# Optimization experiments

Hardware: AMD Instinct MI355X
Metric: run time of the kernel (lower is better)

## Reference

```python
import math, functools
import jax, jax.numpy as jnp
from jax import lax

D_MODEL = 1024
BATCH = 8
SEQ = 2048
DEPTH = 4
DEC_BATCH = 128
DEC_SEQ = 8
PAST_LEN = 8192

HEAD_DIM = 64
ATTN_W = D_MODEL // 2
N_Q_HEADS = ATTN_W // HEAD_DIM
N_KV_HEADS = N_Q_HEADS // 4
Q_GROUP = N_Q_HEADS // N_KV_HEADS
KV_W = N_KV_HEADS * HEAD_DIM
WINDOW = 128
BLOCK = 128
ROT_DIM = HEAD_DIM // 4
ROPE_THETA = 500000.0
SSM_W = D_MODEL - ATTN_W
SSM_GROUP_CH = 16
N_SSM_GROUPS = SSM_W // SSM_GROUP_CH
SSM_STATE = 64
DT_MIN = 1e-3
DT_MAX = 1e-1
MIX_W = ATTN_W + SSM_W
IN_W = ATTN_W + 2 * KV_W + ATTN_W + 2 * SSM_W
SPLIT_IDX = (ATTN_W, ATTN_W + KV_W, ATTN_W + 2 * KV_W, 2 * ATTN_W + 2 * KV_W,
             2 * ATTN_W + 2 * KV_W + SSM_W)
EPS = 1e-6
NEG_INF = -1e30


def rms_norm(x, g):
    xf = x.astype(jnp.float32)
    y = xf * lax.rsqrt(jnp.mean(xf * xf, axis=-1, keepdims=True) + EPS)
    return (y * g.astype(jnp.float32)).astype(x.dtype)


def rope_partial(x, pos):
    half = ROT_DIM // 2
    inv = ROPE_THETA ** (-jnp.arange(half, dtype=jnp.float32) / half)
    ang = pos.astype(jnp.float32)[:, None] * inv[None, :]
    cos = jnp.cos(ang)[:, None, :].astype(x.dtype)
    sin = jnp.sin(ang)[:, None, :].astype(x.dtype)
    x1 = x[..., :half]
    x2 = x[..., half:ROT_DIM]
    return jnp.concatenate([x1 * cos - x2 * sin, x2 * cos + x1 * sin, x[..., ROT_DIM:]], axis=-1)


def sink_attention(q, k, v, mask, sinks):
    s = jnp.einsum('...qhgd,...khd->...hgqk', q, k).astype(jnp.float32) * (HEAD_DIM ** -0.5)
    s = jnp.where(mask, s, NEG_INF)
    sink = sinks.astype(jnp.float32).reshape(N_KV_HEADS, Q_GROUP)[:, :, None, None]
    m = jnp.maximum(jnp.max(s, axis=-1, keepdims=True), sink)
    p = jnp.exp(s - m)
    p = p / (jnp.sum(p, axis=-1, keepdims=True) + jnp.exp(sink - m))
    return jnp.einsum('...hgqk,...khd->...qhgd', p.astype(v.dtype), v)


def attend_prompt(q, k, v, sinks):
    Bn, L = q.shape[0], q.shape[1]
    nb = L // BLOCK
    qb = q.reshape(Bn, nb, BLOCK, N_KV_HEADS, Q_GROUP, HEAD_DIM)
    kb = k.reshape(Bn, nb, BLOCK, N_KV_HEADS, HEAD_DIM)
    vb = v.reshape(Bn, nb, BLOCK, N_KV_HEADS, HEAD_DIM)
    kk = jnp.concatenate([jnp.concatenate([jnp.zeros_like(kb[:, :1]), kb[:, :-1]], axis=1), kb], axis=2)
    vv = jnp.concatenate([jnp.concatenate([jnp.zeros_like(vb[:, :1]), vb[:, :-1]], axis=1), vb], axis=2)
    blk = jnp.arange(nb)[:, None]
    qpos = blk * BLOCK + jnp.arange(BLOCK)[None, :]
    kpos = (blk - 1) * BLOCK + jnp.arange(2 * BLOCK)[None, :]
    diff = qpos[:, :, None] - kpos[:, None, :]
    mask = (diff >= 0) & (diff <= WINDOW) & (kpos[:, None, :] >= 0)
    out = sink_attention(qb, kk, vv, mask[:, None, None], sinks)
    return out.reshape(Bn, L, ATTN_W)


def attend_sample(buf_k, buf_v, q, k, v, sinks):
    Bn, T = q.shape[0], q.shape[1]
    w = buf_k.shape[1]
    kk = jnp.concatenate([buf_k.astype(k.dtype), k], axis=1)
    vv = jnp.concatenate([buf_v.astype(v.dtype), v], axis=1)
    qpos = PAST_LEN + jnp.arange(T)
    kpos = PAST_LEN - w + jnp.arange(w + T)
    diff = qpos[:, None] - kpos[None, :]
    mask = (diff >= 0) & (diff <= WINDOW)
    qg = q.reshape(Bn, T, N_KV_HEADS, Q_GROUP, HEAD_DIM)
    out = sink_attention(qg, kk, vv, mask, sinks)
    return out.reshape(Bn, T, ATTN_W)


def complex_scan_combine(e1, e2):
    a1r, a1i, b1r, b1i = e1
    a2r, a2i, b2r, b2i = e2
    ar = a1r * a2r - a1i * a2i
    ai = a1r * a2i + a1i * a2r
    br = a2r * b1r - a2i * b1i + b2r
    bi = a2r * b1i + a2i * b1r + b2i
    return (ar, ai, br, bi)


def s5_branch(u, h0_re, h0_im, a_re, a_im, log_dt, b_re, b_im, c_re, c_im, d, w_glu, b_glu):
    f32 = jnp.float32
    Bn, L = u.shape[0], u.shape[1]
    uf = u.astype(f32).reshape(Bn, L, N_SSM_GROUPS, SSM_GROUP_CH)
    a_re = a_re.astype(f32)
    a_im = a_im.astype(f32)
    dt = jnp.exp(log_dt.astype(f32))[:, None]
    mag = jnp.exp(a_re * dt)
    abar_re = mag * jnp.cos(a_im * dt)
    abar_im = mag * jnp.sin(a_im * dt)
    den = a_re * a_re + a_im * a_im
    nr = abar_re - 1.0
    coef_re = (nr * a_re + abar_im * a_im) / den
    coef_im = (abar_im * a_re - nr * a_im) / den
    br = b_re.astype(f32)
    bi = b_im.astype(f32)
    bb_re = coef_re[..., None] * br - coef_im[..., None] * bi
    bb_im = coef_re[..., None] * bi + coef_im[..., None] * br
    bu_re = jnp.einsum('gpc,blgc->blgp', bb_re, uf)
    bu_im = jnp.einsum('gpc,blgc->blgp', bb_im, uf)
    a_seq_re = jnp.broadcast_to(abar_re, (1, L, N_SSM_GROUPS, SSM_STATE))
    a_seq_im = jnp.broadcast_to(abar_im, (1, L, N_SSM_GROUPS, SSM_STATE))
    acum_re, acum_im, hz_re, hz_im = lax.associative_scan(
        complex_scan_combine, (a_seq_re, a_seq_im, bu_re, bu_im), axis=1)
    s_re = h0_re.astype(f32)[:, None]
    s_im = h0_im.astype(f32)[:, None]
    h_re = hz_re + acum_re * s_re - acum_im * s_im
    h_im = hz_im + acum_re * s_im + acum_im * s_re
    y = (jnp.einsum('gcp,blgp->blgc', c_re.astype(f32), h_re)
         - jnp.einsum('gcp,blgp->blgc', c_im.astype(f32), h_im)
         + d.astype(f32) * uf)
    y = jax.nn.gelu(y.reshape(Bn, L, SSM_W))
    y = y * jax.nn.sigmoid(y @ w_glu.astype(f32) + b_glu.astype(f32))
    return y.astype(u.dtype), h_re[:, -1].astype(h0_re.dtype), h_im[:, -1].astype(h0_im.dtype)


def decoder_layer(x, c, pos, attend, h0_re, h0_im, norm_g, w_ada, b_ada, w_in, sinks,
                  a_re, a_im, log_dt, b_re, b_im, c_re, c_im, d, w_glu, b_glu, w_out):
    Bn, L = x.shape[0], x.shape[1]
    mod = jax.nn.silu(c) @ w_ada + b_ada
    shift, scale, gate = jnp.split(mod[:, None, :], 3, axis=-1)
    h = rms_norm(x, norm_g) * (1.0 + scale) + shift
    proj = h @ w_in
    q, k, v, za, u, zs = jnp.split(proj, SPLIT_IDX, axis=-1)
    q = rope_partial(q.reshape(Bn, L, N_Q_HEADS, HEAD_DIM), pos)
    k = rope_partial(k.reshape(Bn, L, N_KV_HEADS, HEAD_DIM), pos)
    v = v.reshape(Bn, L, N_KV_HEADS, HEAD_DIM)
    ya = attend(q, k, v, sinks)
    ys, hT_re, hT_im = s5_branch(u, h0_re, h0_im, a_re, a_im, log_dt, b_re, b_im,
                                 c_re, c_im, d, w_glu, b_glu)
    mix = jnp.concatenate([ya * jax.nn.silu(za), ys * jax.nn.silu(zs)], axis=-1)
    x = x + gate * (mix @ w_out)
    return x, k, v, hT_re, hT_im


def setup_inputs(seed: int = 0) -> dict:
    key = jax.random.key(seed)
    ks = jax.random.split(key, 26)
    f32 = jnp.float32
    win_buf = min(WINDOW, PAST_LEN)
    nrm = lambda k, s: jax.random.normal(k, s, f32)
    return {
        "x_prompt": nrm(ks[0], (BATCH, SEQ, D_MODEL)),
        "x_sample": nrm(ks[1], (DEC_BATCH, DEC_SEQ, D_MODEL)),
        "cache_k": nrm(ks[2], (DEPTH, DEC_BATCH, win_buf, N_KV_HEADS, HEAD_DIM)),
        "cache_v": nrm(ks[3], (DEPTH, DEC_BATCH, win_buf, N_KV_HEADS, HEAD_DIM)),
        "state_ssm_re": 0.3 * nrm(ks[4], (DEPTH, DEC_BATCH, N_SSM_GROUPS, SSM_STATE)),
        "state_ssm_im": 0.3 * nrm(ks[5], (DEPTH, DEC_BATCH, N_SSM_GROUPS, SSM_STATE)),
        "c_prompt": nrm(ks[6], (BATCH, D_MODEL)),
        "c_sample": nrm(ks[7], (DEC_BATCH, D_MODEL)),
        "norm_g": 1.0 + 0.05 * nrm(ks[8], (DEPTH, D_MODEL)),
        "w_ada": 0.3 * D_MODEL ** -0.5 * nrm(ks[9], (DEPTH, D_MODEL, 3 * D_MODEL)),
        "b_ada": 0.01 * nrm(ks[10], (DEPTH, 3 * D_MODEL)),
        "w_in": D_MODEL ** -0.5 * nrm(ks[11], (DEPTH, D_MODEL, IN_W)),
        "attn_sinks": 0.5 * nrm(ks[12], (DEPTH, N_Q_HEADS)),
        "ssm_a_re": -0.5 + 0.01 * nrm(ks[13], (DEPTH, N_SSM_GROUPS, SSM_STATE)),
        "ssm_a_im": math.pi * jnp.arange(SSM_STATE, dtype=f32)
                    + 0.01 * nrm(ks[14], (DEPTH, N_SSM_GROUPS, SSM_STATE)),
        "ssm_log_dt": jax.random.uniform(ks[15], (DEPTH, N_SSM_GROUPS), f32,
                                         math.log(DT_MIN), math.log(DT_MAX)),
        "ssm_b_re": (2 * SSM_GROUP_CH) ** -0.5 * nrm(ks[16], (DEPTH, N_SSM_GROUPS, SSM_STATE, SSM_GROUP_CH)),
        "ssm_b_im": (2 * SSM_GROUP_CH) ** -0.5 * nrm(ks[17], (DEPTH, N_SSM_GROUPS, SSM_STATE, SSM_GROUP_CH)),
        "ssm_c_re": SSM_STATE ** -0.5 * nrm(ks[18], (DEPTH, N_SSM_GROUPS, SSM_GROUP_CH, SSM_STATE)),
        "ssm_c_im": SSM_STATE ** -0.5 * nrm(ks[19], (DEPTH, N_SSM_GROUPS, SSM_GROUP_CH, SSM_STATE)),
        "ssm_d": nrm(ks[20], (DEPTH, N_SSM_GROUPS, SSM_GROUP_CH)),
        "w_glu": SSM_W ** -0.5 * nrm(ks[21], (DEPTH, SSM_W, SSM_W)),
        "b_glu": 0.01 * nrm(ks[22], (DEPTH, SSM_W)),
        "w_out": MIX_W ** -0.5 * nrm(ks[23], (DEPTH, MIX_W, D_MODEL)),
        "final_g": 1.0 + 0.05 * nrm(ks[24], (D_MODEL,)),
    }


def reference(x_prompt, x_sample, cache_k, cache_v, state_ssm_re, state_ssm_im, c_prompt, c_sample,
              norm_g, w_ada, b_ada, w_in, attn_sinks, ssm_a_re, ssm_a_im, ssm_log_dt,
              ssm_b_re, ssm_b_im, ssm_c_re, ssm_c_im, ssm_d, w_glu, b_glu, w_out, final_g):
    win_buf = cache_k.shape[2]
    pos_p = jnp.arange(x_prompt.shape[1])
    pos_s = PAST_LEN + jnp.arange(x_sample.shape[1])
    zeros_state = jnp.zeros((x_prompt.shape[0], N_SSM_GROUPS, SSM_STATE), x_prompt.dtype)
    xp, xs = x_prompt, x_sample
    kp_l, vp_l, srp_l, sip_l = [], [], [], []
    ks_l, vs_l, srs_l, sis_l = [], [], [], []
    for l in range(DEPTH):
        params = (norm_g[l], w_ada[l], b_ada[l], w_in[l], attn_sinks[l], ssm_a_re[l], ssm_a_im[l],
                  ssm_log_dt[l], ssm_b_re[l], ssm_b_im[l], ssm_c_re[l], ssm_c_im[l], ssm_d[l],
                  w_glu[l], b_glu[l], w_out[l])
        xp, kp, vp, hr, hi = decoder_layer(xp, c_prompt, pos_p, attend_prompt,
                                           zeros_state, zeros_state, *params)
        kp_l.append(kp[:, -win_buf:])
        vp_l.append(vp[:, -win_buf:])
        srp_l.append(hr)
        sip_l.append(hi)
        att_s = functools.partial(attend_sample, cache_k[l], cache_v[l])
        xs, kn, vn, hr_s, hi_s = decoder_layer(xs, c_sample, pos_s, att_s,
                                               state_ssm_re[l], state_ssm_im[l], *params)
        ks_l.append(jnp.concatenate([cache_k[l].astype(kn.dtype), kn], axis=1)[:, -win_buf:])
        vs_l.append(jnp.concatenate([cache_v[l].astype(vn.dtype), vn], axis=1)[:, -win_buf:])
        srs_l.append(hr_s)
        sis_l.append(hi_s)
    y_prompt = rms_norm(xp, final_g)
    y_sample = rms_norm(xs, final_g)
    new_k_prompt = jnp.stack(kp_l)
    new_v_prompt = jnp.stack(vp_l)
    new_ssm_re_prompt = jnp.stack(srp_l)
    new_ssm_im_prompt = jnp.stack(sip_l)
    new_k_sample = jnp.stack(ks_l)
    new_v_sample = jnp.stack(vs_l)
# ... rest of the reference not shown
```

## Files before the change

### kernel.hip

```cpp
#include <hip/hip_runtime.h>
#include <hip/hip_cooperative_groups.h>
#include <cstdio>
namespace cg = cooperative_groups;


#define USE_XCC_MAP 0
#define REP_PREP 1
#define REP_MOD 1
#define REP_NORM 1
#define REP_INPROJ 1
#define REP_ATTN 1
#define REP_GLU 1
#define REP_OUT0 1
typedef unsigned short u16;
using bf16x8 = __attribute__((ext_vector_type(8))) short;
using s16x4  = __attribute__((ext_vector_type(4))) short;
using f32x4  = __attribute__((ext_vector_type(4))) float;
using f32x16 = __attribute__((ext_vector_type(16))) float;
using u32x2  = __attribute__((ext_vector_type(2))) unsigned;
using u32x4  = __attribute__((ext_vector_type(4))) unsigned;
typedef __bf16 bf16_2 __attribute__((ext_vector_type(2)));
typedef float float_2 __attribute__((ext_vector_type(2)));
#define DI __device__ __forceinline__

constexpr int D = 1024, NB = 8, SEQ = 2048, DEPTH = 4, DB = 128, DS = 8;
constexpr int NTOK_P = NB * SEQ;
constexpr int NTOK = NTOK_P + DB * DS;
constexpr int INW = 2304;
constexpr int NROWS_C = NB + DB;
constexpr int PAST = 8192;
constexpr int TCH = 16;
constexpr int NCH_P = NTOK_P / TCH;
constexpr size_t O_KP = 17825792, O_VP = 18350080, O_SRP = 18874368, O_SIP = 18939904,
                 O_KS = 19005440, O_VS = 27394048, O_SRS = 35782656, O_SIS = 36831232;

struct Params {
  const float *x_prompt, *x_sample, *cache_k, *cache_v, *st_re, *st_im, *c_prompt, *c_sample,
      *norm_g, *w_ada, *b_ada, *w_in, *sinks, *a_re, *a_im, *log_dt, *b_re, *b_im, *c_re, *c_im,
      *ssm_d, *w_glu, *b_glu, *w_out, *final_g;
  float* out;
  char* ws;
  int phase_lo, phase_hi;
};
constexpr size_t al256(size_t x) { return (x + 255) & ~(size_t)255; }
constexpr int LDA = 1088;
constexpr int LDH = 576;
constexpr int LDV = 2112;
constexpr int LDB1 = 320;
constexpr int LDB2 = 448;
constexpr size_t W_WT_IN = 0;
constexpr size_t W_WT_GLU = W_WT_IN + al256((size_t)4 * 2304 * LDA * 2);
constexpr size_t W_WT_OUT = W_WT_GLU + al256((size_t)4 * 512 * LDH * 2);
constexpr size_t W_SC = W_WT_OUT + al256((size_t)4 * 1024 * LDA * 2);
constexpr size_t W_MOD = W_SC + al256((size_t)256 * 1024 * 2);
constexpr size_t W_MIX = W_MOD + al256((size_t)4 * NROWS_C * 3072 * 4);
constexpr size_t W_HN = W_MIX;
constexpr size_t W_WT_ADA = W_MIX;
constexpr size_t W_Q = W_MIX + al256((size_t)NTOK * LDA * 2);
constexpr size_t W_YG = W_Q + al256((size_t)NTOK * LDH * 2);
constexpr size_t W_K = W_YG + al256((size_t)NTOK * LDH * 2);
constexpr size_t W_VT = W_K + al256((size_t)NTOK * 128 * 2);
constexpr size_t W_ZA = W_VT + al256(((size_t)NB * 128 * LDV + (size_t)DB * 128 * 8) * 2);
constexpr size_t W_U = W_ZA + al256((size_t)NTOK * LDH * 2);
constexpr size_t W_ZS = W_U + al256((size_t)NTOK * LDH * 2);
constexpr size_t W_BT1 = W_ZS + al256((size_t)NTOK * LDH * 2);
constexpr size_t W_BT2 = W_BT1 + al256((size_t)128 * 128 * LDB1 * 2);
constexpr size_t W_APOW = W_BT2 + al256((size_t)128 * 256 * LDB2 * 2);
constexpr size_t W_CARRY_P = W_APOW + al256((size_t)128 * 256 * 4);
constexpr size_t W_CARRY_S = W_CARRY_P + al256((size_t)NCH_P * 32 * 128 * 2);
constexpr size_t W_ROPE = W_CARRY_S + al256((size_t)DB * 32 * 128 * 2);
constexpr size_t W_BAR = W_ROPE + al256((size_t)2 * 2056 * 8 * 4);
constexpr size_t W_QUEUE = W_BAR + (size_t)3456 * 4;
constexpr size_t W_TOTAL = W_BAR + al256((size_t)(3456 + 4 * 64) * 4);


DI int TID() { int t = threadIdx.x; asm volatile("" : "+v"(t)); return t; }
DI int BID() { int b = blockIdx.x; asm volatile("" : "+s"(b)); return b; }
DI char* WS(const Params& p) { size_t z = 0; asm volatile("" : "+s"(z)); return p.ws + z; }
DI float* OUTP(const Params& p) { size_t z = 0; asm volatile("" : "+s"(z)); return p.out + z; }

DI unsigned pack2(float a, float b) {
  float_2 f = {a, b};
  bf16_2 r = __builtin_convertvector(f, bf16_2);
  return __builtin_bit_cast(unsigned, r);
}
DI u16 f2bf(float a) { return (u16)(pack2(a, 0.f) & 0xffffu); }
DI float bf2f(u16 v) { return __uint_as_float(((unsigned)v) << 16); }
DI float silu_f(float x) { return x / (1.f + __expf(-x)); }
DI float sigmoid_f(float x) { return 1.f / (1.f + __expf(-x)); }
DI float gelu_tanh(float x) {
  float u = 0.7978845608028654f * (x + 0.044715f * x * x * x);
  return x / (1.f + __expf(-2.f * u));
}
DI const float* xrow_in(const Params& p, int m) {
  return m < NTOK_P ? p.x_prompt + (size_t)m * D : p.x_sample + (size_t)(m - NTOK_P) * D;
}
DI int brow_of(int m) { return m < NTOK_P ? (m >> 11) : NB + ((m - NTOK_P) >> 3); }
template <int MI, class AL, class EP>
DI void gemm_tile(u16* sm, int m0, int n0, int K, AL al, const u16* __restrict__ Bt, int ldb,
                  int bskip_at, int bskip, EP ep) {
  constexpr int BM = 32 * MI;
  u16* As = sm;
  u16* Bs = sm + 2 * BM * 72;
  const int tid = TID(), lane = tid & 63, wid = tid >> 6;
  const int wr = wid >> 1, wc = wid & 1, fr = lane & 15, fq = lane >> 4;
  const int lrow = tid >> 3, lk = (tid & 7) * 8;
  f32x4 acc[MI][4];
#pragma unroll
  for (int m = 0; m < MI; ++m)
#pragma unroll
    for (int n = 0; n < 4; ++n) acc[m][n] = f32x4{0.f, 0.f, 0.f, 0.f};
  bf16x8 pa0[MI], pb0[4], pa1[MI], pb1[4];
  const int nk = K >> 6;
  auto gload = [&](bf16x8* pa, bf16x8* pb, int kt) {
    int k = kt * 64 + lk;
    int kb = k + (k >= bskip_at ? bskip : 0);
#pragma unroll
    for (int i = 0; i < MI; ++i) pa[i] = al(m0 + lrow + 32 * i, k);
#pragma unroll
    for (int i = 0; i < 4; ++i) pb[i] = *(const bf16x8*)(Bt + (size_t)(n0 + lrow + 32 * i) * ldb + kb);
  };
  auto lstore = [&](const bf16x8* pa, const bf16x8* pb, int buf) {
#pragma unroll
    for (int i = 0; i < MI; ++i) *(bf16x8*)(As + buf * BM * 72 + (lrow + 32 * i) * 72 + lk) = pa[i];
#pragma unroll
    for (int i = 0; i < 4; ++i) *(bf16x8*)(Bs + buf * 9216 + (lrow + 32 * i) * 72 + lk) = pb[i];
  };
  auto compute = [&](int cur) {
    const u16* Ac = As + cur * BM * 72 + (wr * MI * 16 + fr) * 72 + fq * 8;
    const u16* Bc = Bs + cur * 9216 + (wc * 64 + fr) * 72 + fq * 8;
    bf16x8 af[2][MI], bv[2][4];
#pragma unroll
    for (int kk = 0; kk < 2; ++kk) {
#pragma unroll
      for (int n = 0; n < 4; ++n) bv[kk][n] = *(const bf16x8*)(Bc + n * 16 * 72 + kk * 32);
#pragma unroll
      for (int m = 0; m < MI; ++m) af[kk][m] = *(const bf16x8*)(Ac + m * 16 * 72 + kk * 32);
    }
    __builtin_amdgcn_sched_barrier(0);
#pragma unroll
    for (int kk = 0; kk < 2; ++kk)
#pragma unroll
      for (int m = 0; m < MI; ++m)
#pragma unroll
        for (int n = 0; n < 4; ++n)
          acc[m][n] = __builtin_amdgcn_mfma_f32_16x16x32_bf16(af[kk][m], bv[kk][n], acc[m][n], 0, 0, 0);
    __builtin_amdgcn_sched_barrier(0);
  };
  gload(pa0, pb0, 0);
  gload(pa1, pb1, 1);
  lstore(pa0, pb0, 0);
  __syncthreads();
  int kt = 0;
  for (; kt + 2 < nk; kt += 2) {
    gload(pa0, pb0, kt + 2);
    compute(0);
    lstore(pa1, pb1, 1);
    __syncthreads();
    gload(pa1, pb1, kt + 3);
    compute(1);
    lstore(pa0, pb0, 0);
    __syncthreads();
  }
  compute(0);
  lstore(pa1, pb1, 1);
  __syncthreads();
  compute(1);
  __syncthreads();
  float* Cs = (float*)sm;
#pragma unroll
  for (int m = 0; m < MI; ++m)
#pragma unroll
    for (int n = 0; n < 4; ++n)
#pragma unroll
      for (int j = 0; j < 4; ++j)
        Cs[(wr * MI * 16 + m * 16 + fq * 4 + j) * 132 + wc * 64 + n * 16 + fr] = acc[m][n][j];
  __syncthreads();
  ep(Cs);
  __syncthreads();
}
template <int BM, class F>
DI void for_chunks(F f) {
  const int tid = TID();
#pragma unroll 2
  for (int it = 0; it < BM / 16; ++it) {
    int idx = tid + 256 * it;
    f(idx >> 4, (idx & 15) * 8);
  }
}
DI void ld8(const float* s, float* v) {
  float4 a = *(const float4*)s, b = *(const float4*)(s + 4);
  v[0] = a.x; v[1] = a.y; v[2] = a.z; v[3] = a.w; v[4] = b.x; v[5] = b.y; v[6] = b.z; v[7] = b.w;
}
DI void st8(float* d, const float* v) {
  *(float4*)d = float4{v[0], v[1], v[2], v[3]};
  *(float4*)(d + 4) = float4{v[4], v[5], v[6], v[7]};
}
DI void st8bf(u16* d, const float* v) {
  u32x4 o = {pack2(v[0], v[1]), pack2(v[2], v[3]), pack2(v[4], v[5]), pack2(v[6], v[7])};
  *(u32x4*)d = o;
}
DI void ld8bf(const u16* s, float* v) {
  u32x4 o = *(const u32x4*)s;
#pragma unroll
  for (int e = 0; e < 4; ++e) { v[2 * e] = __uint_as_float(o[e] << 16); v[2 * e + 1] = __uint_as_float(o[e] & 0xffff0000u); }
}

DI void transpose_tile(float* tl, const float* __restrict__ src, int ldn, u16* __restrict__ dst, int ldk, int kt, int nt) {
  const int tid = TID();
#pragma unroll
  for (int i = 0; i < 4; ++i) {
    int kk = (tid >> 4) + 16 * i, c4 = (tid & 15) * 4;
    float4 v = *(const float4*)(src + (size_t)(kt * 64 + kk) * ldn + nt * 64 + c4);
    tl[kk * 65 + c4 + 0] = v.x; tl[kk * 65 + c4 + 1] = v.y; tl[kk * 65 + c4 + 2] = v.z; tl[kk * 65 + c4 + 3] = v.w;
  }
  __syncthreads();
  {
    int n = tid >> 2, ks = (tid & 3) * 16;
    u32x4 o0, o1;
#pragma unroll
    for (int e = 0; e < 4; ++e) {
      o0[e] = pack2(tl[(ks + 2 * e) * 65 + n], tl[(ks + 2 * e + 1) * 65 + n]);
      o1[e] = pack2(tl[(ks + 8 + 2 * e) * 65 + n], tl[(ks + 8 + 2 * e + 1) * 65 + n]);
    }
    u16* d = dst + (size_t)(nt * 64 + n) * ldk + kt * 64 + ks;
    *(u32x4*)d = o0;
    *(u32x4*)(d + 8) = o1;
  }
  __syncthreads();
}
DI void ssm_tables(const Params& p, float* sm, int lg, int cq) {
  float* pwr = sm;            float* pwi = pwr + 17 * 64;
  float* bbr = pwi + 17 * 64; float* bbi = bbr + 1024;
  float* cr = bbi + 1024;     float* ci = cr + 1024;
  float* Kt = ci + 1024;
  const int tid = TID();
  const float dt = expf(p.log_dt[lg]);
  const float* are = p.a_re + lg * 64;
  const float* aim = p.a_im + lg * 64;
  for (int idx = tid; idx < 17 * 64; idx += 256) {
    int pp = idx & 63, tau = idx >> 6;
    float mag = expf(are[pp] * dt * (float)tau);
    float sn, cs;
    sincosf(aim[pp] * dt * (float)tau, &sn, &cs);
    pwr[idx] = mag * cs; pwi[idx] = mag * sn;
  }
  {
    int pp = tid >> 2, c0 = (tid & 3) * 4;
    float ar = are[pp], ai = aim[pp];
    float x = ar * dt, y = ai * dt;
    float sn, cs, sh, chh;
    sincosf(y, &sn, &cs);
    sincosf(0.5f * y, &sh, &chh);
    float em1 = expm1f(x);
    float nr = em1 * cs - 2.f * sh * sh;
    float ni = (em1 + 1.f) * sn;
    float den = ar * ar + ai * ai;
    float cre = (nr * ar + ni * ai) / den;
    float cim = (ni * ar - nr * ai) / den;
#pragma unroll
    for (int e = 0; e < 4; ++e) {
      float br = p.b_re[(size_t)lg * 1024 + pp * 16 + c0 + e];
      float bi = p.b_im[(size_t)lg * 1024 + pp * 16 + c0 + e];
      bbr[pp * 16 + c0 + e] = cre * br - cim * bi;
      bbi[pp * 16 + c0 + e] = cre * bi + cim * br;
    }
  }
  for (int idx = tid; idx < 1024; idx += 256) {
    cr[idx] = p.c_re[(size_t)lg * 1024 + idx];
    ci[idx] = p.c_im[(size_t)lg * 1024 + idx];
  }
  __syncthreads();
#pragma unroll 1
  for (int e = tid; e < 1024; e += 256) {
    int tau = e >> 6, cl = (e >> 4) & 3, c2 = e & 15, c = cq * 4 + cl;
    float s = 0.f;
#pragma unroll 8
    for (int pp = 0; pp < 64; ++pp) {
      float wr_ = pwr[tau * 64 + pp], wi_ = pwi[tau * 64 + pp];
      float br = bbr[pp * 16 + c2], bi = bbi[pp * 16 + c2];
      float zr = wr_ * br - wi_ * bi, zi = wr_ * bi + wi_ * br;
      s += cr[c * 64 + pp] * zr - ci[c * 64 + pp] * zi;
    }
// ... 162 lines not shown
        u16* qd = ((u16*)(WS(p) + W_Q));
        u16* kd = ((u16*)(WS(p) + W_K));
        for_chunks<128>([&](int row, int c8) {
          const int m = m0 + row;
          const bool is_p = m < NTOK_P;
          int b, pos, ridx;
          if (is_p) { b = m >> 11; pos = m & 2047; ridx = pos; }
          else { int rr = m - NTOK_P; b = rr >> 3; pos = rr & 7; ridx = 2048 + pos; }
          float v[8];
          const float* c = Cs + row * 132 + c8;
          ld8(c, v);
          const int dd = c8 & 63;
          if (dd < 16) {
            float cs[8], sn[8], o[8];
            ld8(rope + ridx * 8, cs);
            ld8(rope + 2056 * 8 + ridx * 8, sn);
            if (dd == 0) { ld8(c + 8, o);
#pragma unroll
              for (int e = 0; e < 8; ++e) v[e] = v[e] * cs[e] - o[e] * sn[e];
            } else { ld8(c - 8, o);
#pragma unroll
              for (int e = 0; e < 8; ++e) v[e] = v[e] * cs[e] + o[e] * sn[e];
            }
          }
          if (nt < 4) st8bf(qd + (size_t)m * LDH + n0 + c8, v);
          else {
            st8bf(kd + (size_t)m * 128 + c8, v);
            if (is_p) { if (pos >= SEQ - 128) st8(out + O_KP + ((size_t)(l * NB + b) * 128 + (pos - (SEQ - 128))) * 128 + c8, v); }
            else st8(out + O_KS + ((size_t)(l * DB + b) * 128 + 120 + pos) * 128 + c8, v);
          }
        });
      } else if (nt == 5) {
        u16* vT = ((u16*)(WS(p) + W_VT));
        const int tid = TID();
#pragma unroll 2
        for (int it = 0; it < 8; ++it) {
          int idx = tid + 256 * it, col = idx & 127, rg = idx >> 7;
          const int m = m0 + rg * 8;
          float v[8];
#pragma unroll
          for (int e = 0; e < 8; ++e) v[e] = Cs[(rg * 8 + e) * 132 + col];
          if (m < NTOK_P) {
            int b = m >> 11, pos0 = m & 2047;
            st8bf(vT + ((size_t)(b * 128 + col)) * LDV + pos0, v);
            if (pos0 >= SEQ - 128) {
#pragma unroll
              for (int e = 0; e < 8; ++e) out[O_VP + ((size_t)(l * NB + b) * 128 + (pos0 + e - (SEQ - 128))) * 128 + col] = v[e];
            }
          } else {
            int b = (m - NTOK_P) >> 3;
            st8bf(vT + (size_t)NB * 128 * LDV + ((size_t)(b * 128 + col)) * 8, v);
#pragma unroll
            for (int e = 0; e < 8; ++e) out[O_VS + ((size_t)(l * DB + b) * 128 + 120 + e) * 128 + col] = v[e];
          }
        }
      } else {
        u16* dst; int cb;
        if (nt < 10) { dst = ((u16*)(WS(p) + W_ZA)); cb = n0 - 768; }
        else if (nt < 14) { dst = ((u16*)(WS(p) + W_U)); cb = n0 - 1280; }
        else { dst = ((u16*)(WS(p) + W_ZS)); cb = n0 - 1792; }
        const bool is_u = (nt >= 10) && (nt < 14);
        for_chunks<128>([&](int row, int c8) {
          float v[8];
          ld8(Cs + row * 132 + c8, v);
          const int c = cb + c8;
          if (is_u) st8bf(dst + ((size_t)(c >> 4) * NTOK + (m0 + row)) * 16 + (c & 15), v);
          else st8bf(dst + (size_t)(m0 + row) * LDH + c, v);
        });
      }
    };
    gemm_tile<4>((u16*)smem, m0, n0, 1024, al, Bt, LDA, 1 << 30, 0, ep);
  }
}

DI int crow(int i, int h) { return (i & 3) + 8 * (i >> 2) + 4 * h; }

template <bool SAMPLE>
DI void attn_task(const Params& p, int l, const u16* Ks, const u16* Vt, int VS, int koff, int kp0,
                  const u16* qptr, int qp, float sink, int tok_base, int head_base) {
  const int lane = TID() & 63, r = lane & 31, h = lane >> 5;
  bf16x8 qf[4];
#pragma unroll
  for (int s = 0; s < 4; ++s) qf[s] = *(const bf16x8*)(qptr + 16 * s + 8 * h);
  u16 zz[32];
#pragma unroll
  for (int i = 0; i < 16; ++i) {
    int row = crow(i, h);
    int tok, head;
    if (SAMPLE) { tok = tok_base + (row & 7); head = head_base + (row >> 3); }
    else { tok = tok_base + row; head = head_base; }
#pragma unroll
    for (int dt = 0; dt < 2; ++dt) zz[i * 2 + dt] = ((const u16*)(WS(p) + W_ZA))[(size_t)tok * LDH + head * 64 + dt * 32 + r];
  }
  f32x16 sc[5];
#pragma unroll
  for (int t = 0; t < 5; ++t) {
    f32x16 acc;
#pragma unroll
    for (int i = 0; i < 16; ++i) acc[i] = 0.f;
#pragma unroll
    for (int s = 0; s < 4; ++s) {
      bf16x8 a = *(const bf16x8*)(Ks + (koff + t * 32 + r) * 72 + 16 * s + 8 * h);
      acc = __builtin_amdgcn_mfma_f32_32x32x16_bf16(a, qf[s], acc, 0, 0, 0);
    }
    sc[t] = acc;
  }
  float m = sink;
#pragma unroll
  for (int t = 0; t < 5; ++t)
#pragma unroll
    for (int i = 0; i < 16; ++i) {
      int kp = kp0 + koff + t * 32 + crow(i, h);
      int df = qp - kp;
      bool valid = (df >= 0) && (df <= 128) && (kp >= 0);
      float s = valid ? sc[t][i] * 0.125f : -1e30f;
      sc[t][i] = s;
      m = fmaxf(m, s);
    }
  m = fmaxf(m, __shfl_xor(m, 32));
  float lsum = 0.f;
#pragma unroll
  for (int t = 0; t < 5; ++t)
#pragma unroll
    for (int i = 0; i < 16; ++i) {
      float e = __expf(sc[t][i] - m);
      sc[t][i] = e;
      lsum += e;
    }
  lsum += __shfl_xor(lsum, 32);
  float inv = 1.f / (lsum + __expf(sink - m));
  f32x16 o[2];
#pragma unroll
  for (int i = 0; i < 16; ++i) { o[0][i] = 0.f; o[1][i] = 0.f; }
#pragma unroll
  for (int t = 0; t < 5; ++t)
#pragma unroll
    for (int s = 0; s < 2; ++s) {
      u32x4 pk;
#pragma unroll
      for (int e = 0; e < 4; ++e) pk[e] = pack2(sc[t][8 * s + 2 * e], sc[t][8 * s + 2 * e + 1]);
      bf16x8 pa = __builtin_bit_cast(bf16x8, pk);
      int kb = koff + t * 32 + 16 * s + 4 * h;
#pragma unroll
      for (int dt = 0; dt < 2; ++dt) {
        const u16* vp = Vt + (dt * 32 + r) * VS + kb;
        s16x4 lo = *(const s16x4*)vp;
        s16x4 hi = *(const s16x4*)(vp + 8);
        bf16x8 vb = __builtin_shufflevector(lo, hi, 0, 1, 2, 3, 4, 5, 6, 7);
        o[dt] = __builtin_amdgcn_mfma_f32_32x32x16_bf16(pa, vb, o[dt], 0, 0, 0);
      }
    }
#pragma unroll
  for (int i = 0; i < 16; ++i) {
    int row = crow(i, h);
    float iq = __shfl(inv, row);
    int tok, head;
    if (SAMPLE) { tok = tok_base + (row & 7); head = head_base + (row >> 3); }
    else { tok = tok_base + row; head = head_base; }
#pragma unroll
    for (int dt = 0; dt < 2; ++dt) {
      int c = head * 64 + dt * 32 + r;
      float z = bf2f(zz[i * 2 + dt]);
      ((u16*)(WS(p) + W_MIX))[(size_t)tok * LDA + c] = f2bf(o[dt][i] * iq * silu_f(z));
    }
  }
}

DI void attn_prompt_item(const Params& p, char* smem, int l, int it) {
  const int tid = TID(), wid = tid >> 6, lane = tid & 63;
  const int b = it >> 6, h = (it >> 5) & 1, n = (it >> 1) & 15, half = it & 1;
  const int qb = n * 128 + half * 64, kstart = qb - 128;
  u16* Ks = (u16*)smem;
  u16* Vt = Ks + 192 * 72;
  for (int idx = tid; idx < 192 * 8; idx += 256) {
    int key = idx >> 3, ch = idx & 7, pos = kstart + key;
    bf16x8 v = {0, 0, 0, 0, 0, 0, 0, 0};
    if (pos >= 0) v = *(const bf16x8*)(((u16*)(WS(p) + W_K)) + ((size_t)(b * SEQ + pos)) * 128 + h * 64 + ch * 8);
    *(bf16x8*)(Ks + key * 72 + ch * 8) = v;
  }
  for (int idx = tid; idx < 64 * 24; idx += 256) {
    int d = idx / 24, ch = idx - d * 24, pos0 = kstart + ch * 8;
    s16x4 lo = {0, 0, 0, 0}, hi = {0, 0, 0, 0};
    if (pos0 >= 0) {
      const u16* src = ((u16*)(WS(p) + W_VT)) + ((size_t)((b * 2 + h) * 64 + d)) * LDV + pos0;
      lo = *(const s16x4*)src; hi = *(const s16x4*)(src + 4);
    }
    *(s16x4*)(Vt + d * 196 + ch * 8) = lo;
    *(s16x4*)(Vt + d * 196 + ch * 8 + 4) = hi;
  }
  __syncthreads();
  const int head = h * 4 + wid;
  const float sink = p.sinks[l * 8 + head];
#pragma unroll 1
  for (int r = 0; r < 2; ++r) {
    int q0 = qb + r * 32;
    const u16* qptr = ((u16*)(WS(p) + W_Q)) + ((size_t)(b * SEQ + q0 + (lane & 31))) * LDH + head * 64;
    attn_task<false>(p, l, Ks, Vt, 196, r * 32, kstart, qptr, q0 + (lane & 31), sink, b * SEQ + q0, head);
  }
  __syncthreads();
}

DI void attn_sample_item(const Params& p, char* smem, int l, int it) {
  const int tid = TID(), wid = tid >> 6, lane = tid & 63;
  const int b = it >> 1, h = it & 1;
  u16* Ks = (u16*)smem;
  u16* Vt = Ks + 160 * 72;
  const float* ck = p.cache_k + ((size_t)(l * DB + b)) * 16384 + h * 64;
  const float* cv = p.cache_v + ((size_t)(l * DB + b)) * 16384 + h * 64;
  for (int idx = tid; idx < 160 * 16; idx += 256) {
    int key = idx >> 4, c4 = (idx & 15) * 4;
    u32x2 o = {0u, 0u};
    if (key < 128) {
      float4 v = *(const float4*)(ck + (size_t)key * 128 + c4);
      o[0] = pack2(v.x, v.y); o[1] = pack2(v.z, v.w);
    } else if (key < 136) {
      o = *(const u32x2*)(((u16*)(WS(p) + W_K)) + ((size_t)(NTOK_P + b * 8 + key - 128)) * 128 + h * 64 + c4);
    }
    *(u32x2*)(Ks + key * 72 + c4) = o;
  }
  for (int idx = tid; idx < 128 * 16; idx += 256) {
    int key = idx >> 4, c4 = (idx & 15) * 4;
    float4 v = *(const float4*)(cv + (size_t)key * 128 + c4);
    Vt[(c4 + 0) * 164 + key] = f2bf(v.x);
    Vt[(c4 + 1) * 164 + key] = f2bf(v.y);
    Vt[(c4 + 2) * 164 + key] = f2bf(v.z);
    Vt[(c4 + 3) * 164 + key] = f2bf(v.w);
  }
  if (tid < 64) {
    int d = tid;
    const u16* src = ((u16*)(WS(p) + W_VT)) + (size_t)NB * 128 * LDV + ((size_t)((b * 2 + h) * 64 + d)) * 8;
    s16x4 lo = *(const s16x4*)src, hi = *(const s16x4*)(src + 4);
    s16x4 z = {0, 0, 0, 0};
    u16* dst = Vt + d * 164 + 128;
    *(s16x4*)dst = lo; *(s16x4*)(dst + 4) = hi;
// ... 33 lines not shown
        size_t si = ((size_t)(l * DB + b) * 32 + g) * 64 + pp;
        ld8(p.st_re + si, hr); ld8(p.st_im + si, hi);
        ld8(ap + 128 + pp, ar); ld8(ap + 192 + pp, ai);
#pragma unroll
        for (int e = 0; e < 8; ++e) o[e] = im ? (ar[e] * hi[e] + ai[e] * hr[e] + s[e]) : (ar[e] * hr[e] - ai[e] * hi[e] + s[e]);
        st8(out + (im ? O_SIS : O_SRS) + si, o);
        st8bf(cr + ((size_t)g * DB + b) * 128 + c8, im ? hi : hr);
      });
    } else {
      const int b = mt;
      const int pp = tid & 63, sg = tid >> 6;
      const float ar = ap[pp], ai = ap[64 + pp];
      float hr = 0.f, hi = 0.f;
#pragma unroll 4
      for (int j = sg * 32; j < sg * 32 + 32; ++j) {
        float sr = Cs[j * 132 + pp], si = Cs[j * 132 + 64 + pp];
        float nr = ar * hr - ai * hi + sr, ni = ar * hi + ai * hr + si;
        hr = nr; hi = ni;
      }
      float pr = ar, pi = ai;
#pragma unroll
      for (int q = 0; q < 5; ++q) { float t = pr * pr - pi * pi; pi = 2.f * pr * pi; pr = t; }
      float* Ls = Cs + 128 * 132;
      Ls[sg * 128 + pp] = hr; Ls[sg * 128 + 64 + pp] = hi;
      __syncthreads();
      float cr_ = 0.f, ci_ = 0.f;
      for (int s2 = 0; s2 < sg; ++s2) {
        float lr = Ls[s2 * 128 + pp], li = Ls[s2 * 128 + 64 + pp];
        float nr = pr * cr_ - pi * ci_ + lr, ni = pr * ci_ + pi * cr_ + li;
        cr_ = nr; ci_ = ni;
      }
      hr = cr_; hi = ci_;
#pragma unroll 4
      for (int j = sg * 32; j < sg * 32 + 32; ++j) {
        float sr = Cs[j * 132 + pp], si = Cs[j * 132 + 64 + pp];
        Cs[j * 132 + pp] = hr; Cs[j * 132 + 64 + pp] = hi;
        float nr = ar * hr - ai * hi + sr, ni = ar * hi + ai * hr + si;
        hr = nr; hi = ni;
      }
      if (sg == 3) {
        out[O_SRP + ((size_t)(l * NB + b) * 32 + g) * 64 + pp] = hr;
        out[O_SIP + ((size_t)(l * NB + b) * 32 + g) * 64 + pp] = hi;
      }
      __syncthreads();
      u16* cr = ((u16*)(WS(p) + W_CARRY_P));
      for_chunks<128>([&](int row, int c8) {
        float v[8];
        ld8(Cs + row * 132 + c8, v);
        st8bf(cr + ((size_t)g * NCH_P + (b * 128 + row)) * 128 + c8, v);
      });
    }
  };
  const u16* Bt = ((u16*)(WS(p) + W_BT1)) + (size_t)(l * 32 + g) * 128 * LDB1 + (smp ? 128 : 0);
  gemm_tile<4>((u16*)smem, mt * 128, 0, smp ? 128 : 256, al, Bt, LDB1, 1 << 30, 0, ep);
}

DI void ssm_y_tile(const Params& p, char* smem, int l, int it) {
  {
    const bool smp = it >= 512;
    int g, mt, nt;
    if (smp) { g = it - 512; mt = 0; nt = 0; }
    else { g = it & 31; nt = (it >> 5) & 1; mt = it >> 6; }
    const int KU = (smp || nt == 0) ? 128 : 256;
    const int m0 = mt * 128, n0 = nt * 128;
    const u16* U = ((u16*)(WS(p) + W_U));
    const u16* CR = smp ? ((u16*)(WS(p) + W_CARRY_S)) : ((u16*)(WS(p) + W_CARRY_P));
    auto al = [&](int row, int k) {
      if (k < KU) {
        int tok = smp ? (NTOK_P + row * 8 + (k >> 4)) : (row * 16 + (k >> 4));
        return *(const bf16x8*)(U + ((size_t)g * NTOK + tok) * 16 + (k & 15));
      } else {
        return *(const bf16x8*)(CR + ((size_t)g * (smp ? DB : NCH_P) + row) * 128 + (k - KU));
      }
    };
    auto ep = [&](const float* Cs) {
      u16* yg = ((u16*)(WS(p) + W_YG));
      for_chunks<128>([&](int row, int c8) {
        int col = n0 + c8, t = col >> 4, c0 = col & 15;
        int tok = smp ? (NTOK_P + (m0 + row) * 8 + t) : ((m0 + row) * 16 + t);
        float v[8];
        ld8(Cs + row * 132 + c8, v);
#pragma unroll
        for (int e = 0; e < 8; ++e) v[e] = gelu_tanh(v[e]);
        st8bf(yg + (size_t)tok * LDH + g * 16 + c0, v);
      });
    };
    const u16* Bt = ((u16*)(WS(p) + W_BT2)) + (size_t)(l * 32 + g) * 256 * LDB2;
    gemm_tile<4>((u16*)smem, m0, n0, KU + 128, al, Bt, LDB2, KU, 256 - KU, ep);
  }
}

DI void phase_attn(const Params& p, char* smem, int l, int* q_slot) {
  unsigned* ctr = (unsigned*)(WS(p) + W_QUEUE) + l * 64;
  for (;;) {
    if (threadIdx.x == 0) *q_slot = (int)atomicAdd(ctr, 1u);
    __syncthreads();
    const int it = __builtin_amdgcn_readfirstlane(*q_slot);
    __syncthreads();
    if (it >= 1056) break;
    if (it < 256) {
      const int b = it >> 5, g = it & 31;
      ssm_g1_tile(p, smem, l, it);
      __threadfence_block();
      asm volatile("s_waitcnt vmcnt(0)" ::: "memory");
      __syncthreads();
      ssm_y_tile(p, smem, l, b * 64 + g);
      ssm_y_tile(p, smem, l, b * 64 + 32 + g);
    } else if (it < 768) {
      attn_prompt_item(p, smem, l, it - 256);
    } else if (it < 1024) {
      attn_sample_item(p, smem, l, it - 768);
    } else {
      ssm_g1_tile(p, smem, l, 256 + (it - 1024));
      __threadfence_block();
      asm volatile("s_waitcnt vmcnt(0)" ::: "memory");
      __syncthreads();
      ssm_y_tile(p, smem, l, 512 + (it - 1024));
    }
  }
}

DI void phase_glu(const Params& p, char* smem, int l, int vx, int vj) {
  constexpr int MI = 2, BM = 32 * MI;
  constexpr int MT = NTOK / BM, NT = 4;
  const u16* Bt = ((u16*)(WS(p) + W_WT_GLU)) + (size_t)l * 512 * LDH;
  const int xcd = vx, nxb = gridDim.x >> 3;
  constexpr int MX = MT / 8;
  for (int i = vj; i < MX * NT; i += nxb) {
    int mt = xcd * MX + i / NT, nt = i % NT;
    const int m0 = mt * BM, n0 = nt * 128;
    const u16* A = ((u16*)(WS(p) + W_YG));
    auto al = [&](int row, int k) { return *(const bf16x8*)(A + (size_t)row * LDH + k); };
    auto ep = [&](const float* Cs) {
      const u16* yg = ((u16*)(WS(p) + W_YG));
      const u16* zs = ((u16*)(WS(p) + W_ZS));
      u16* mix = ((u16*)(WS(p) + W_MIX));
      for_chunks<BM>([&](int row, int c8) {
        const int m = m0 + row, col = n0 + c8;
        float v[8], y[8], z[8], bg[8];
        ld8(Cs + row * 132 + c8, v);
        ld8bf(yg + (size_t)m * LDH + col, y);
        ld8bf(zs + (size_t)m * LDH + col, z);
        ld8(p.b_glu + l * 512 + col, bg);
#pragma unroll
        for (int e = 0; e < 8; ++e) v[e] = y[e] * sigmoid_f(v[e] + bg[e]) * silu_f(z[e]);
        st8bf(mix + (size_t)m * LDA + 512 + col, v);
      });
    };
    gemm_tile<MI>((u16*)smem, m0, n0, 512, al, Bt, LDH, 1 << 30, 0, ep);
  }
}

template <int MI>
DI void outproj_tile(const Params& p, char* smem, int l, int m0, int n0) {
  constexpr int BM = 32 * MI;
  const u16* Bt = ((u16*)(WS(p) + W_WT_OUT)) + (size_t)l * 1024 * LDA;
  const u16* A = ((u16*)(WS(p) + W_MIX));
  auto al = [&](int row, int k) { return *(const bf16x8*)(A + (size_t)row * LDA + k); };
  auto ep = [&](const float* Cs) {
    float* out = OUTP(p);
    const float* md = ((float*)(WS(p) + W_MOD));
    for_chunks<BM>([&](int row, int c8) {
      const int m = m0 + row, col = n0 + c8;
      float v[8], gt[8], xo[8];
      ld8(Cs + row * 132 + c8, v);
      ld8(md + ((size_t)l * NROWS_C + brow_of(m)) * 3072 + 2048 + col, gt);
      ld8((l == 0) ? xrow_in(p, m) + col : out + (size_t)m * D + col, xo);
#pragma unroll
      for (int e = 0; e < 8; ++e) v[e] = xo[e] + gt[e] * v[e];
      st8(out + (size_t)m * D + col, v);
    });
  };
  gemm_tile<MI>((u16*)smem, m0, n0, 1024, al, Bt, LDA, 1 << 30, 0, ep);
}
DI void phase_outproj(const Params& p, char* smem, int l, int vx, int vj) {
  const int xcd = vx, nxb = gridDim.x >> 3;
  for (int i = vj; i < 16 * 8; i += nxb) outproj_tile<4>(p, smem, l, (xcd * 16 + i / 8) * 128, (i % 8) * 128);
  for (int i = vj; i < 4 * 8; i += nxb) outproj_tile<1>(p, smem, l, NTOK_P + (xcd * 4 + i / 8) * 32, (i % 8) * 128);
}

DI void phase_final(const Params& p) {
  const int lane = TID() & 63, wid = TID() >> 6;
  for (int m = BID() * 4 + wid; m < NTOK; m += gridDim.x * 4) {
    float* xr = OUTP(p) + (size_t)m * D;
    float4 v[4];
    float ss = 0.f;
#pragma unroll
    for (int i = 0; i < 4; ++i) {
      v[i] = *(const float4*)(xr + lane * 4 + 256 * i);
      ss += v[i].x * v[i].x + v[i].y * v[i].y + v[i].z * v[i].z + v[i].w * v[i].w;
    }
#pragma unroll
    for (int o = 32; o > 0; o >>= 1) ss += __shfl_xor(ss, o);
    float rstd = rsqrtf(ss * (1.f / D) + 1e-6f);
#pragma unroll
    for (int i = 0; i < 4; ++i) {
      int c = lane * 4 + 256 * i;
      float4 gg = *(const float4*)(p.final_g + c);
      float4 o = {v[i].x * rstd * gg.x, v[i].y * rstd * gg.y, v[i].z * rstd * gg.z, v[i].w * rstd * gg.w};
      *(float4*)(xr + c) = o;
    }
  }
}

#define XB_TMO      128
#define XB_XCNT(j)  (256  + 64 * (j))
#define XB_XSUB(j)  (1280 + 64 * (j))
#define XB_XGEN(j)  (2304 + 64 * (j))
#define XB_TOP      3328
#define XB_TOPGEN   3392
#define XCD_BAR_WORDS 3456
#define XB_SPIN_CAP (1u << 18)
#define LAS __attribute__((address_space(3)))
DI unsigned xb_ld(unsigned* p)              { return __hip_atomic_load(p, __ATOMIC_RELAXED, __HIP_MEMORY_SCOPE_AGENT); }
DI unsigned xb_add(unsigned* p, unsigned v) { return __hip_atomic_fetch_add(p, v, __ATOMIC_RELAXED, __HIP_MEMORY_SCOPE_AGENT); }
DI unsigned xb_xcc_id() { return (unsigned)__builtin_amdgcn_s_getreg((3 << 11) | 20) & 0xFu; }
#define XB_SPIN(cond, bar) do { unsigned _sp = 0; while (cond) { __builtin_amdgcn_s_sleep(1); \
    if ((++_sp & 255u) == 0u) { if (xb_ld(&(bar)[XB_TMO])) break; if (_sp > XB_SPIN_CAP) { atomicAdd(&(bar)[XB_TMO], 1u); break; } } } } while (0)
struct XcdBarrier { unsigned* bar; unsigned x; volatile LAS unsigned* st; };
DI XcdBarrier xcd_barrier_post(unsigned* bar, volatile LAS unsigned* st) {
  XcdBarrier b; b.bar = bar; b.x = xb_xcc_id(); b.st = st;
  if (threadIdx.x == 0) st[2] = xb_add(&bar[XB_XCNT(b.x)], 1u);
  return b;
}
DI void xcd_barrier_complete(unsigned* bar, unsigned x, unsigned& nloc, unsigned& nx, unsigned& bal) {
  const unsigned G = gridDim.x * gridDim.y * gridDim.z;
  unsigned sum, cnt, mine, sp = 0u, even;
  for (;;) {
    sum = 0u; cnt = 0u; mine = 0u; even = 1u;
#pragma unroll
    for (unsigned j = 0; j < 16; ++j) { const unsigned c = xb_ld(&bar[XB_XCNT(j)]); sum += c; cnt += (c > 0u) ? 1u : 0u; mine = (j == x) ? c : mine;
      if (c != ((j < 8u) ? (G >> 3) : 0u)) even = 0u; }
    if (sum == G) break;
    __builtin_amdgcn_s_sleep(1);
    if ((++sp & 255u) == 0u) { if (xb_ld(&bar[XB_TMO])) break; if (sp > XB_SPIN_CAP) { atomicAdd(&bar[XB_TMO], 1u); break; } }
  }
  nloc = mine > 0u ? mine : 1u; nx = cnt > 0u ? cnt : 1u;
  bal = (sum == G && even) ? 2u : 1u;
}
DI void xcd_barrier(const XcdBarrier& b) {
  asm volatile("s_waitcnt vmcnt(0)" ::: "memory");
  __syncthreads();
  if (threadIdx.x == 0) {
    unsigned* bar = b.bar;
    __builtin_amdgcn_s_waitcnt(0);
    unsigned nloc = b.st[0], nx = b.st[1];
    if (nloc == 0u) { unsigned bal; xcd_barrier_complete(bar, b.x, nloc, nx, bal); b.st[0] = nloc; b.st[1] = nx; b.st[3] = bal; }
    const unsigned old = xb_add(&bar[XB_XSUB(b.x)], 1u);
    const unsigned gen = old / nloc;
    if (old + 1u == (gen + 1u) * nloc) {
      __builtin_amdgcn_fence(__ATOMIC_RELEASE, "agent");
      asm volatile("s_waitcnt vmcnt(0)" ::: "memory");
      const unsigned og = xb_add(&bar[XB_TOP], 1u);
      const unsigned tg = og / nx;
      if (og + 1u == (tg + 1u) * nx) xb_add(&bar[XB_TOPGEN], 1u);
      else XB_SPIN(xb_ld(&bar[XB_TOPGEN]) == tg, bar);
      __builtin_amdgcn_fence(__ATOMIC_ACQUIRE, "agent");
      xb_add(&bar[XB_XGEN(b.x)], 1u);
      asm volatile("s_waitcnt vmcnt(0)" ::: "memory");
    } else {
      XB_SPIN(xb_ld(&bar[XB_XGEN(b.x)]) == gen, bar);
      __builtin_amdgcn_fence(__ATOMIC_ACQUIRE, "agent");
      asm volatile("s_waitcnt vmcnt(0)" ::: "memory");
    }
  }
  __syncthreads();
}
constexpr int N_PHASES = 2 + 5 * DEPTH + 1;

__global__ void __launch_bounds__(256, 2) fwd_kernel(Params p) {
  __shared__ __attribute__((aligned(16))) char smem[73728];
  __shared__ uint4 xb_words;
  __shared__ int q_slot;
  cg::grid_group grid = cg::this_grid();
  if (threadIdx.x == 0) xb_words = make_uint4(0u, 0u, 0u, 0u);
  __syncthreads();
  XcdBarrier xb = xcd_barrier_post((unsigned*)(p.ws + W_BAR), (volatile LAS unsigned*)&xb_words);
  if (p.phase_lo < 0) grid.sync();
  for (int ph = p.phase_lo; ph < p.phase_hi; ++ph) {
    int vx = BID() & 7, vj = BID() >> 3;
    if (USE_XCC_MAP && xb.st[3] == 2u) { vx = (int)xb.x; vj = (int)xb.st[2]; }
    vx = __builtin_amdgcn_readfirstlane(vx); vj = __builtin_amdgcn_readfirstlane(vj);
    if (ph == 0) { for (int r = 0; r < REP_PREP; ++r) phase_prep(p, smem); }
    else if (ph == 1) { for (int r = 0; r < REP_MOD; ++r) phase_mod(p, smem); }
    else if (ph == N_PHASES - 1) phase_final(p);
    else {
      int l = (ph - 2) / 5, s = (ph - 2) % 5;
      switch (s) {
        case 0: for (int r = 0; r < REP_NORM; ++r) phase_norm(p, l); break;
        case 1: for (int r = 0; r < REP_INPROJ; ++r) phase_inproj(p, smem, l, vx, vj); break;
        case 2: phase_attn(p, smem, l, &q_slot); break;
        case 3: for (int r = 0; r < REP_GLU; ++r) phase_glu(p, smem, l, vx, vj); break;
        default: for (int r = 0; r < (l == 0 ? REP_OUT0 : 1); ++r) phase_outproj(p, smem, l, vx, vj); break;
      }
    }
    if (ph + 1 < p.phase_hi) xcd_barrier(xb);
  }
}

extern "C" void kernel_launch(void* const* d_in, const int* in_sizes, int n_in, void* d_out, int out_size,
                              void* d_ws, size_t ws_size, hipStream_t stream) {
  static int grid_blocks = 0;
  if (!grid_blocks) {
    int dev = 0, cus = 0, per_cu = 0;
    hipGetDevice(&dev);
    hipDeviceGetAttribute(&cus, hipDeviceAttributeMultiprocessorCount, dev);
    hipOccupancyMaxActiveBlocksPerMultiprocessor(&per_cu, fwd_kernel, 256, 0);
    if (per_cu > 2) per_cu = 2;
    if (per_cu < 1) per_cu = 1;
    grid_blocks = cus * per_cu;
  }
  Params p{};
  const float** fp = (const float**)&p;
  for (int i = 0; i < 25; ++i) fp[i] = (const float*)d_in[i];
  p.out = (float*)d_out;
  p.ws = (char*)d_ws;
  if (W_TOTAL > ws_size) fprintf(stderr, "workspace too small: need %zu have %zu\n", (size_t)W_TOTAL, ws_size);
  hipMemsetAsync((char*)d_ws + W_BAR, 0, (size_t)(3456 + 4 * 64) * 4, stream);
  p.phase_lo = 0; p.phase_hi = N_PHASES;
  void* args[] = {&p};
  hipError_t e = hipLaunchCooperativeKernel((void*)fwd_kernel, dim3(grid_blocks), dim3(256), args, 0, stream);
  if (e != hipSuccess) fprintf(stderr, "cooperative launch failed: %s (grid %d)\n", hipGetErrorString(e), grid_blocks);
}
```

Baseline: 1.600 ms.

## Fold GLU GEMM into attention phase with per-batch SSM completion counters

Removes the separate GLU phase and its grid-wide barrier. GLU tiles now join the attention/SSM work queue and spin on per-batch chain-completion counters, so GLU work can overlap remaining attention items. SSM y outputs are written with cache-bypassing stores so other CUs see them, and the gate loads in the attention task move after the MFMA loops to lower register pressure. This adds spin-wait risk, including a bounded timeout that could read incomplete data, plus larger GLU tiles and extra atomics.

```diff
diff --git a/kernel.hip b/kernel.hip
--- a/kernel.hip
+++ b/kernel.hip
@@ -71,7 +71,7 @@
 constexpr size_t W_ROPE = W_CARRY_S + al256((size_t)DB * 32 * 128 * 2);
 constexpr size_t W_BAR = W_ROPE + al256((size_t)2 * 2056 * 8 * 4);
 constexpr size_t W_QUEUE = W_BAR + (size_t)3456 * 4;
-constexpr size_t W_TOTAL = W_BAR + al256((size_t)(3456 + 4 * 64) * 4);
+constexpr size_t W_TOTAL = W_BAR + al256((size_t)(3456 + 4 * 16 * 64) * 4);
 
 
 DI int TID() { int t = threadIdx.x; asm volatile("" : "+v"(t)); return t; }
@@ -199,6 +199,10 @@
 DI void st8bf(u16* d, const float* v) {
   u32x4 o = {pack2(v[0], v[1]), pack2(v[2], v[3]), pack2(v[4], v[5]), pack2(v[6], v[7])};
   *(u32x4*)d = o;
+}
+DI void st8bf_wt(u16* d, const float* v) {
+  u32x4 o = {pack2(v[0], v[1]), pack2(v[2], v[3]), pack2(v[4], v[5]), pack2(v[6], v[7])};
+  asm volatile("global_store_dwordx4 %0, %1, off sc0 sc1" :: "v"(d), "v"(o) : "memory");
 }
 DI void ld8bf(const u16* s, float* v) {
   u32x4 o = *(const u32x4*)s;
@@ -527,16 +531,6 @@
   bf16x8 qf[4];
 #pragma unroll
   for (int s = 0; s < 4; ++s) qf[s] = *(const bf16x8*)(qptr + 16 * s + 8 * h);
-  u16 zz[32];
-#pragma unroll
-  for (int i = 0; i < 16; ++i) {
-    int row = crow(i, h);
-    int tok, head;
-    if (SAMPLE) { tok = tok_base + (row & 7); head = head_base + (row >> 3); }
-    else { tok = tok_base + row; head = head_base; }
-#pragma unroll
-    for (int dt = 0; dt < 2; ++dt) zz[i * 2 + dt] = ((const u16*)(WS(p) + W_ZA))[(size_t)tok * LDH + head * 64 + dt * 32 + r];
-  }
   f32x16 sc[5];
 #pragma unroll
   for (int t = 0; t < 5; ++t) {
@@ -595,6 +589,16 @@
         o[dt] = __builtin_amdgcn_mfma_f32_32x32x16_bf16(pa, vb, o[dt], 0, 0, 0);
       }
     }
+  u16 zz[32];
+#pragma unroll
+  for (int i = 0; i < 16; ++i) {
+    int row = crow(i, h);
+    int tok, head;
+    if (SAMPLE) { tok = tok_base + (row & 7); head = head_base + (row >> 3); }
+    else { tok = tok_base + row; head = head_base; }
+#pragma unroll
+    for (int dt = 0; dt < 2; ++dt) zz[i * 2 + dt] = ((const u16*)(WS(p) + W_ZA))[(size_t)tok * LDH + head * 64 + dt * 32 + r];
+  }
 #pragma unroll
   for (int i = 0; i < 16; ++i) {
     int row = crow(i, h);
@@ -794,7 +798,7 @@
         ld8(Cs + row * 132 + c8, v);
 #pragma unroll
         for (int e = 0; e < 8; ++e) v[e] = gelu_tanh(v[e]);
-        st8bf(yg + (size_t)tok * LDH + g * 16 + c0, v);
+        st8bf_wt(yg + (size_t)tok * LDH + g * 16 + c0, v);
       });
     };
     const u16* Bt = ((u16*)(WS(p) + W_BT2)) + (size_t)(l * 32 + g) * 256 * LDB2;
@@ -802,14 +806,56 @@
   }
 }
 
+template <int MI>
+DI void glu_tile(const Params& p, char* smem, int l, int m0, int n0) {
+  constexpr int BM = 32 * MI;
+  const u16* Bt = ((u16*)(WS(p) + W_WT_GLU)) + (size_t)l * 512 * LDH;
+  const u16* A = ((u16*)(WS(p) + W_YG));
+  auto al = [&](int row, int k) { return *(const bf16x8*)(A + (size_t)row * LDH + k); };
+  auto ep = [&](const float* Cs) {
+    const u16* yg = ((u16*)(WS(p) + W_YG));
+    const u16* zs = ((u16*)(WS(p) + W_ZS));
+    u16* mix = ((u16*)(WS(p) + W_MIX));
+    for_chunks<BM>([&](int row, int c8) {
+      const int m = m0 + row, col = n0 + c8;
+      float v[8], y[8], z[8], bg[8];
+      ld8(Cs + row * 132 + c8, v);
+      ld8bf(yg + (size_t)m * LDH + col, y);
+      ld8bf(zs + (size_t)m * LDH + col, z);
+      ld8(p.b_glu + l * 512 + col, bg);
+#pragma unroll
+      for (int e = 0; e < 8; ++e) v[e] = y[e] * sigmoid_f(v[e] + bg[e]) * silu_f(z[e]);
+      st8bf(mix + (size_t)m * LDA + 512 + col, v);
+    });
+  };
+  gemm_tile<MI>((u16*)smem, m0, n0, 512, al, Bt, LDH, 1 << 30, 0, ep);
+}
+DI void chain_done(unsigned* cnt) {
+  asm volatile("s_waitcnt vmcnt(0)" ::: "memory");
+  __syncthreads();
+  (void)__hip_atomic_fetch_add(cnt, 1u, __ATOMIC_RELAXED, __HIP_MEMORY_SCOPE_AGENT);
+}
+DI void wait_chains(unsigned* cnt, unsigned need) {
+  unsigned sp = 0;
+  for (;;) {
+    const unsigned v = (unsigned)__builtin_amdgcn_readfirstlane((int)__hip_atomic_load(cnt, __ATOMIC_RELAXED, __HIP_MEMORY_SCOPE_AGENT));
+    if (v >= need) break;
+    __builtin_amdgcn_s_sleep(8);
+    if (++sp > (1u << 14)) break;
+  }
+  __builtin_amdgcn_fence(__ATOMIC_ACQUIRE, "agent");
+  asm volatile("s_waitcnt vmcnt(0)" ::: "memory");
+  __syncthreads();
+}
+
 DI void phase_attn(const Params& p, char* smem, int l, int* q_slot) {
-  unsigned* ctr = (unsigned*)(WS(p) + W_QUEUE) + l * 64;
+  unsigned* base = (unsigned*)(WS(p) + W_QUEUE) + (size_t)l * 16 * 64;
   for (;;) {
-    if (threadIdx.x == 0) *q_slot = (int)atomicAdd(ctr, 1u);
+    if (threadIdx.x == 0) *q_slot = (int)atomicAdd(base, 1u);
     __syncthreads();
     const int it = __builtin_amdgcn_readfirstlane(*q_slot);
     __syncthreads();
-    if (it >= 1056) break;
+    if (it >= 1696) break;
     if (it < 256) {
       const int b = it >> 5, g = it & 31;
       ssm_g1_tile(p, smem, l, it);
@@ -818,48 +864,27 @@
       __syncthreads();
       ssm_y_tile(p, smem, l, b * 64 + g);
       ssm_y_tile(p, smem, l, b * 64 + 32 + g);
-    } else if (it < 768) {
-      attn_prompt_item(p, smem, l, it - 256);
-    } else if (it < 1024) {
-      attn_sample_item(p, smem, l, it - 768);
-    } else {
-      ssm_g1_tile(p, smem, l, 256 + (it - 1024));
+      chain_done(base + (1 + b) * 64);
+    } else if (it < 288) {
+      ssm_g1_tile(p, smem, l, it);
       __threadfence_block();
       asm volatile("s_waitcnt vmcnt(0)" ::: "memory");
       __syncthreads();
-      ssm_y_tile(p, smem, l, 512 + (it - 1024));
-    }
-  }
-}
-
-DI void phase_glu(const Params& p, char* smem, int l, int vx, int vj) {
-  constexpr int MI = 2, BM = 32 * MI;
-  constexpr int MT = NTOK / BM, NT = 4;
-  const u16* Bt = ((u16*)(WS(p) + W_WT_GLU)) + (size_t)l * 512 * LDH;
-  const int xcd = vx, nxb = gridDim.x >> 3;
-  constexpr int MX = MT / 8;
-  for (int i = vj; i < MX * NT; i += nxb) {
-    int mt = xcd * MX + i / NT, nt = i % NT;
-    const int m0 = mt * BM, n0 = nt * 128;
-    const u16* A = ((u16*)(WS(p) + W_YG));
-    auto al = [&](int row, int k) { return *(const bf16x8*)(A + (size_t)row * LDH + k); };
-    auto ep = [&](const float* Cs) {
-      const u16* yg = ((u16*)(WS(p) + W_YG));
-      const u16* zs = ((u16*)(WS(p) + W_ZS));
-      u16* mix = ((u16*)(WS(p) + W_MIX));
-      for_chunks<BM>([&](int row, int c8) {
-        const int m = m0 + row, col = n0 + c8;
-        float v[8], y[8], z[8], bg[8];
-        ld8(Cs + row * 132 + c8, v);
-        ld8bf(yg + (size_t)m * LDH + col, y);
-        ld8bf(zs + (size_t)m * LDH + col, z);
-        ld8(p.b_glu + l * 512 + col, bg);
-#pragma unroll
-        for (int e = 0; e < 8; ++e) v[e] = y[e] * sigmoid_f(v[e] + bg[e]) * silu_f(z[e]);
-        st8bf(mix + (size_t)m * LDA + 512 + col, v);
-      });
-    };
-    gemm_tile<MI>((u16*)smem, m0, n0, 512, al, Bt, LDH, 1 << 30, 0, ep);
+      ssm_y_tile(p, smem, l, 512 + (it - 256));
+      chain_done(base + 9 * 64);
+    } else if (it < 800) {
+      attn_prompt_item(p, smem, l, it - 288);
+    } else if (it < 1056) {
+      attn_sample_item(p, smem, l, it - 800);
+    } else if (it < 1568) {
+      const int t = it - 1056, mt = t >> 2, nt = t & 3;
+      wait_chains(base + (1 + (mt >> 4)) * 64, 32u * 256u);
+      glu_tile<4>(p, smem, l, mt * 128, nt * 128);
+    } else {
+      const int t = it - 1568, mt = t >> 2, nt = t & 3;
+      wait_chains(base + 9 * 64, 32u * 256u);
+      glu_tile<1>(p, smem, l, NTOK_P + mt * 32, nt * 128);
+    }
   }
 }
 
@@ -978,7 +1003,7 @@
   }
   __syncthreads();
 }
-constexpr int N_PHASES = 2 + 5 * DEPTH + 1;
+constexpr int N_PHASES = 2 + 4 * DEPTH + 1;
 
 __global__ void __launch_bounds__(256, 2) fwd_kernel(Params p) {
   __shared__ __attribute__((aligned(16))) char smem[73728];
@@ -997,13 +1022,12 @@
     else if (ph == 1) { for (int r = 0; r < REP_MOD; ++r) phase_mod(p, smem); }
     else if (ph == N_PHASES - 1) phase_final(p);
     else {
-      int l = (ph - 2) / 5, s = (ph - 2) % 5;
+      int l = (ph - 2) / 4, s = (ph - 2) % 4;
       switch (s) {
         case 0: for (int r = 0; r < REP_NORM; ++r) phase_norm(p, l); break;
         case 1: for (int r = 0; r < REP_INPROJ; ++r) phase_inproj(p, smem, l, vx, vj); break;
         case 2: phase_attn(p, smem, l, &q_slot); break;
-        case 3: for (int r = 0; r < REP_GLU; ++r) phase_glu(p, smem, l, vx, vj); break;
-        default: for (int r = 0; r < (l == 0 ? REP_OUT0 : 1); ++r) phase_outproj(p, smem, l, vx, vj); break;
+        default: phase_outproj(p, smem, l, vx, vj); break;
       }
     }
     if (ph + 1 < p.phase_hi) xcd_barrier(xb);
@@ -1028,7 +1052,7 @@
   p.out = (float*)d_out;
   p.ws = (char*)d_ws;
   if (W_TOTAL > ws_size) fprintf(stderr, "workspace too small: need %zu have %zu\n", (size_t)W_TOTAL, ws_size);
-  hipMemsetAsync((char*)d_ws + W_BAR, 0, (size_t)(3456 + 4 * 64) * 4, stream);
+  hipMemsetAsync((char*)d_ws + W_BAR, 0, (size_t)(3456 + 4 * 16 * 64) * 4, stream);
   p.phase_lo = 0; p.phase_hi = N_PHASES;
   void* args[] = {&p};
   hipError_t e = hipLaunchCooperativeKernel((void*)fwd_kernel, dim3(grid_blocks), dim3(256), args, 0, stream);
```

Result: no change. 1.581 ms (-1.2%).
